# Performance work log

Hardware: AMD Instinct MI355X
Metric: run time of the kernel (lower is better)

The kernel has to match this reference:

```python
import jax, jax.numpy as jnp
from jax import lax

D_MODEL = 1024
BATCH = 1
SEQ = 16384
DEPTH = 1
DEC_BATCH = 16
DEC_SEQ = 32
PAST_LEN = 1024

CHUNK = 64
Q_BLOCK = 128

A_HEADS = 8
A_HEAD_DIM = 64
D_A = A_HEADS * A_HEAD_DIM
DECAY_LORA = 64
AAA_LORA = 64
GATE_LORA = 128
A_COLS = 3 * D_A + DECAY_LORA + AAA_LORA + GATE_LORA
A_SPLITS = (D_A, 2 * D_A, 3 * D_A, 3 * D_A + DECAY_LORA, 3 * D_A + DECAY_LORA + AAA_LORA)
LNX_EPS = A_HEAD_DIM * 1e-5

B_HEADS = 8
Q_LORA = 256
KV_LORA = 128
NOPE_DIM = 64
ROPE_DIM = 32
V_DIM = 64
D_B = B_HEADS * V_DIM
B_COLS = Q_LORA + KV_LORA + ROPE_DIM
ROPE_BASE = 10000.0
ATTN_SCALE = (NOPE_DIM + ROPE_DIM) ** -0.5
RMS_EPS = 1e-6

GATE_COLS = 2 * D_MODEL
N_IN = A_COLS + B_COLS + GATE_COLS

D_FF = -(-8 * D_MODEL // (3 * 256)) * 256
LN_EPS = 1e-5
DN_ALPHA = (2 * DEPTH) ** 0.25
DN_BETA = (8 * DEPTH) ** -0.25


def layer_norm(x, g, b):
    xf = x.astype(jnp.float32)
    mu = jnp.mean(xf, -1, keepdims=True)
    var = jnp.mean(jnp.square(xf - mu), -1, keepdims=True)
    return ((xf - mu) * lax.rsqrt(var + LN_EPS)).astype(x.dtype) * g + b


def rms_norm(x, g):
    xf = x.astype(jnp.float32)
    return (xf * lax.rsqrt(jnp.mean(xf * xf, -1, keepdims=True) + RMS_EPS)).astype(x.dtype) * g


def apply_rope(x, pos):
    half = ROPE_DIM // 2
    inv = ROPE_BASE ** (-jnp.arange(half, dtype=jnp.float32) / half)
    ang = pos.astype(jnp.float32)[:, None] * inv
    shape = (ang.shape[0],) + (1,) * (x.ndim - 3) + (half,)
    cos, sin = jnp.cos(ang).reshape(shape), jnp.sin(ang).reshape(shape)
    x1 = x[..., :half].astype(jnp.float32)
    x2 = x[..., half:].astype(jnp.float32)
    return jnp.concatenate([x1 * cos - x2 * sin, x1 * sin + x2 * cos], -1).astype(x.dtype)


def in_projection(x, w_in):
    p = x @ w_in
    return p[..., :A_COLS], p[..., A_COLS:A_COLS + B_COLS], p[..., A_COLS + B_COLS:]


def wkv_scan(r, w, k, v, aa, bb, s0):
    def step(S, inp):
        r_t, w_t, k_t, v_t, a_t, b_t = inp
        sa = jnp.einsum('bhvk,bhk->bhv', S, a_t)
        S = S * w_t[:, :, None, :] + sa[..., None] * b_t[:, :, None, :] + v_t[..., None] * k_t[:, :, None, :]
        return S, jnp.einsum('bhvk,bhk->bhv', S, r_t)
    xs = tuple(jnp.moveaxis(t, 1, 0) for t in (r, w, k, v, aa, bb))
    s_last, y = lax.scan(step, s0, xs)
    return s_last, jnp.moveaxis(y, 0, 1)


def rwkv_branch(p_a, shift_prev, wkv_prev, mu_shift, w0, w_w2, a0, w_a2, w_g2, k_k, k_a, r_k, lnx_g, lnx_b):
    B, T, _ = p_a.shape
    f32 = jnp.float32
    prev = jnp.concatenate([shift_prev.astype(p_a.dtype), p_a[:, :-1]], axis=1)
    xs = p_a + (prev - p_a) * mu_shift
    r, k, v, wd, ad, gd = jnp.split(xs, A_SPLITS, axis=-1)
    logw = -jax.nn.softplus(-(w0 + jnp.tanh(wd) @ w_w2).astype(f32)) - 0.5
    decay = jnp.exp(-jnp.exp(logw))
    a = jax.nn.sigmoid((a0 + ad @ w_a2).astype(f32))
    g = jax.nn.sigmoid(gd) @ w_g2
    heads = lambda t: t.astype(f32).reshape(B, T, A_HEADS, A_HEAD_DIM)
    kk = heads(k * k_k)
    kk = kk / jnp.maximum(jnp.linalg.norm(kk, axis=-1, keepdims=True), 1e-12)
    a_h = heads(a)
    k_h = heads(k.astype(f32) * (1.0 + (a - 1.0) * k_a.astype(f32)))
    r_h, v_h = heads(r), heads(v)
    s_last, y = wkv_scan(r_h, heads(decay), k_h, v_h, -kk, kk * a_h, wkv_prev.astype(f32))
    mu = jnp.mean(y, -1, keepdims=True)
    var = jnp.mean(jnp.square(y - mu), -1, keepdims=True)
    yn = ((y - mu) * lax.rsqrt(var + LNX_EPS)).reshape(B, T, D_A).astype(p_a.dtype) * lnx_g + lnx_b
    bonus = (jnp.sum(r_h * k_h * r_k.astype(f32), -1, keepdims=True) * v_h).reshape(B, T, D_A)
    out = (yn + bonus.astype(p_a.dtype)) * g
    return out, p_a[:, -1:], s_last.astype(wkv_prev.dtype)


def mla_project(p_b, pos, q_norm_g, w_uq, kv_norm_g):
    B, T, _ = p_b.shape
    cq = rms_norm(p_b[..., :Q_LORA], q_norm_g)
    ckv = rms_norm(p_b[..., Q_LORA:Q_LORA + KV_LORA], kv_norm_g)
    kpe = apply_rope(p_b[..., Q_LORA + KV_LORA:], pos)
    q = (cq @ w_uq).reshape(B, T, B_HEADS, NOPE_DIM + ROPE_DIM)
    return q[..., :NOPE_DIM], apply_rope(q[..., NOPE_DIM:], pos), ckv, kpe


def mla_expand(ckv, w_ukv):
    B, S, _ = ckv.shape
    kv = (ckv @ w_ukv).reshape(B, S, B_HEADS, NOPE_DIM + V_DIM)
    return kv[..., :NOPE_DIM], kv[..., NOPE_DIM:]


def attend(q_nope, q_pe, k_nope, k_pe, v, allowed):
    s = jnp.einsum('bqhd,bkhd->bhqk', q_nope, k_nope) + jnp.einsum('bqhr,bkr->bhqk', q_pe, k_pe)
    s = s.astype(jnp.float32) * ATTN_SCALE
    if allowed is not None:
        s = jnp.where(allowed, s, -jnp.inf)
    p = jax.nn.softmax(s, axis=-1).astype(v.dtype)
    return jnp.einsum('bhqk,bkhd->bqhd', p, v)


def mla_prompt_attention(q_nope, q_pe, k_nope, k_pe, v):
    B, S = q_nope.shape[:2]
    nb = S // Q_BLOCK
    blocks = lambda t: jnp.moveaxis(t.reshape((B, nb, Q_BLOCK) + t.shape[2:]), 1, 0)
    key_chunk = jnp.arange(S) // CHUNK

    def one_block(args):
        i, qn, qp = args
        q_chunk = (i * Q_BLOCK + jnp.arange(Q_BLOCK)) // CHUNK
        allowed = key_chunk[None, :] <= q_chunk[:, None]
        return attend(qn, qp, k_nope, k_pe, v, allowed)

    out = lax.map(one_block, (jnp.arange(nb), blocks(q_nope), blocks(q_pe)))
    return jnp.moveaxis(out, 0, 1).reshape(B, S, D_B)


def merge_and_channel_mix(x, y_a, y_b, g_cols, b_gate, w_o, ln1_g, ln1_b, w_gu, w_down, ln2_g, ln2_b):
    gates = jax.nn.sigmoid(g_cols + b_gate)
    m = gates[..., :D_MODEL] * y_a + gates[..., D_MODEL:] * y_b
    h = layer_norm(DN_ALPHA * x + m @ w_o, ln1_g, ln1_b)
    gu = h @ w_gu
    f = (jax.nn.silu(gu[..., :D_FF]) * gu[..., D_FF:]) @ w_down
    return layer_norm(DN_ALPHA * h + f, ln2_g, ln2_b)


def setup_inputs(seed: int = 0) -> dict:
    key = jax.random.key(seed)
    ks = iter(jax.random.split(key, 48))
    nrm = lambda shape, scale: jax.random.normal(next(ks), shape, jnp.float32) * scale
    return {
        "x_prompt": nrm((BATCH, SEQ, D_MODEL), 1.0),
        "x_sample": nrm((DEC_BATCH, DEC_SEQ, D_MODEL), 1.0),
        "cache_ckv": nrm((DEC_BATCH, PAST_LEN, KV_LORA), 1.0),
        "cache_kpe": nrm((DEC_BATCH, PAST_LEN, ROPE_DIM), 1.0),
        "state_wkv": nrm((DEC_BATCH, A_HEADS, A_HEAD_DIM, A_HEAD_DIM), 0.5),
        "state_shift": nrm((DEC_BATCH, 1, A_COLS), 1.0),
        "w_in": nrm((D_MODEL, N_IN), D_MODEL ** -0.5),
        "mu_shift": jax.random.uniform(next(ks), (A_COLS,), jnp.float32),
        "w0": nrm((D_A,), 0.5) - 0.5,
        "w_w2": nrm((DECAY_LORA, D_A), 0.1 * DECAY_LORA ** -0.5),
        "a0": nrm((D_A,), 0.5),
        "w_a2": nrm((AAA_LORA, D_A), 0.1 * AAA_LORA ** -0.5),
        "w_g2": nrm((GATE_LORA, D_A), GATE_LORA ** -0.5),
        "k_k": 0.85 + nrm((D_A,), 0.05),
        "k_a": 1.0 + nrm((D_A,), 0.05),
        "r_k": nrm((A_HEADS, A_HEAD_DIM), 0.1),
        "lnx_g": 1.0 + nrm((D_A,), 0.05),
        "lnx_b": nrm((D_A,), 0.02),
        "w_pa": nrm((D_A, D_MODEL), D_A ** -0.5),
        "q_norm_g": 1.0 + nrm((Q_LORA,), 0.05),
        "w_uq": nrm((Q_LORA, B_HEADS * (NOPE_DIM + ROPE_DIM)), Q_LORA ** -0.5),
        "kv_norm_g": 1.0 + nrm((KV_LORA,), 0.05),
        "w_ukv": nrm((KV_LORA, B_HEADS * (NOPE_DIM + V_DIM)), KV_LORA ** -0.5),
        "w_pb": nrm((D_B, D_MODEL), D_B ** -0.5),
        "b_gate": nrm((GATE_COLS,), 0.01),
        "w_o": nrm((D_MODEL, D_MODEL), DN_BETA * D_MODEL ** -0.5),
        "ln1_g": 1.0 + nrm((D_MODEL,), 0.05),
        "ln1_b": nrm((D_MODEL,), 0.02),
        "w_gu": nrm((D_MODEL, 2 * D_FF), D_MODEL ** -0.5),
        "w_down": nrm((D_FF, D_MODEL), DN_BETA * D_FF ** -0.5),
        "ln2_g": 1.0 + nrm((D_MODEL,), 0.05),
        "ln2_b": nrm((D_MODEL,), 0.02),
    }


def reference(x_prompt, x_sample, cache_ckv, cache_kpe, state_wkv, state_shift,
              w_in, mu_shift, w0, w_w2, a0, w_a2, w_g2, k_k, k_a, r_k, lnx_g, lnx_b, w_pa,
              q_norm_g, w_uq, kv_norm_g, w_ukv, w_pb,
              b_gate, w_o, ln1_g, ln1_b, w_gu, w_down, ln2_g, ln2_b):
    rwkv_w = (mu_shift, w0, w_w2, a0, w_a2, w_g2, k_k, k_a, r_k, lnx_g, lnx_b)
    tail_w = (b_gate, w_o, ln1_g, ln1_b, w_gu, w_down, ln2_g, ln2_b)

    y_prompt = x_prompt
    ckv_p = kpe_p = wkv_p = shift_p = None
    for _ in range(DEPTH):
        Bp, Tp, _ = y_prompt.shape
        pa, pb, pg = in_projection(y_prompt, w_in)
        shift0 = jnp.zeros((Bp, 1, A_COLS), y_prompt.dtype)
        wkv0 = jnp.zeros((Bp, A_HEADS, A_HEAD_DIM, A_HEAD_DIM), y_prompt.dtype)
        ya_p, shift_p, wkv_p = rwkv_branch(pa, shift0, wkv0, *rwkv_w)
        pos_p = jnp.arange(Tp)
        qn, qp, ckv_p, kpe_p = mla_project(pb, pos_p, q_norm_g, w_uq, kv_norm_g)
        kn, vv = mla_expand(ckv_p, w_ukv)
        yb_p = mla_prompt_attention(qn, qp, kn, kpe_p, vv)
        y_prompt = merge_and_channel_mix(y_prompt, ya_p @ w_pa, yb_p @ w_pb, pg, *tail_w)

    y_sample = x_sample
    ckv_s = kpe_s = wkv_s = shift_s = None
    for _ in range(DEPTH):
        Bs, Ts, _ = y_sample.shape
        pa, pb, pg = in_projection(y_sample, w_in)
        ya_s, shift_s, wkv_s = rwkv_branch(pa, state_shift, state_wkv, *rwkv_w)
        pos_s = PAST_LEN + jnp.arange(Ts)
        qn, qp, ckv_s, kpe_s = mla_project(pb, pos_s, q_norm_g, w_uq, kv_norm_g)
        ckv_all = jnp.concatenate([cache_ckv.astype(ckv_s.dtype), ckv_s], axis=1)
        kpe_all = jnp.concatenate([cache_kpe.astype(kpe_s.dtype), kpe_s], axis=1)
        kn, vv = mla_expand(ckv_all, w_ukv)
        yb_s = attend(qn, qp, kn, kpe_all, vv, None).reshape(Bs, Ts, D_B)
        y_sample = merge_and_channel_mix(y_sample, ya_s @ w_pa, yb_s @ w_pb, pg, *tail_w)

    return (y_prompt, y_sample, ckv_p, kpe_p, wkv_p, shift_p, ckv_s, kpe_s, wkv_s, shift_s)
```

## Files before the change

kernel.hip:

```cpp
#include <hip/hip_runtime.h>
#include <hip/hip_cooperative_groups.h>
#include <cstdio>
#include <cstdint>
namespace cg = cooperative_groups;


#ifndef PROBE_DUP
#define PROBE_DUP -1
#endif
#ifndef MULTI_LAUNCH
#define MULTI_LAUNCH 0
#endif

#define DI __device__ __forceinline__
typedef unsigned short bf16_t;
typedef short bf16x8 __attribute__((ext_vector_type(8)));
typedef short s16x4 __attribute__((ext_vector_type(4)));
typedef float f32x16 __attribute__((ext_vector_type(16)));
typedef float f32x4 __attribute__((ext_vector_type(4)));
typedef float f32x2 __attribute__((ext_vector_type(2)));
typedef unsigned u32x4 __attribute__((ext_vector_type(4)));
typedef unsigned u32x2 __attribute__((ext_vector_type(2)));
typedef __bf16 bf2_t __attribute__((ext_vector_type(2)));

constexpr int NP = 16384, NS = 512, NT = NP + NS;
constexpr int DM = 1024, ACOLS = 1792, BCOLS = 416, PABC = ACOLS + BCOLS  , NIN = 4256;
constexpr int DFF = 2816;
constexpr int PAST = 1024, DSEQ = 32, DB = 16, SKV = PAST + DSEQ  ;
constexpr int NKV = NP + DB * SKV  , NKVP = NKV + 64;
constexpr float DN_ALPHA = 1.189207115002721f;
constexpr float QSCALE = 0.10206207261596575f * 1.4426950408889634f;

constexpr size_t al256(size_t x) { return (x + 255) & ~(size_t)255; }
constexpr size_t O_WIN = 0;
constexpr size_t O_WUQ = O_WIN + al256((size_t)NIN * 1024 * 2);
constexpr size_t O_WUKV = O_WUQ + al256(768 * 256 * 2);
constexpr size_t O_WPA = O_WUKV + al256(1024 * 128 * 2);
constexpr size_t O_WPB = O_WPA + al256(1024 * 512 * 2);
constexpr size_t O_WO = O_WPB + al256(1024 * 512 * 2);
constexpr size_t O_WGU = O_WO + al256(1024 * 1024 * 2);
constexpr size_t O_WDN = O_WGU + al256((size_t)5632 * 1024 * 2);
constexpr size_t O_WW2 = O_WDN + al256((size_t)1024 * 2816 * 2);
constexpr size_t O_WA2 = O_WW2 + al256(512 * 64 * 2);
constexpr size_t O_WG2 = O_WA2 + al256(512 * 64 * 2);
constexpr size_t O_ROPE = O_WG2 + al256(512 * 128 * 2);
constexpr size_t O_CTR = O_ROPE + al256((size_t)NT * 32 * 4);
constexpr size_t O_PAB = O_CTR + 16384;
constexpr size_t SZ_T512 = (size_t)NT * 512 * 2;
constexpr size_t O_SIN = O_PAB + al256((size_t)NT * PABC * 2);
constexpr size_t O_G = O_SIN + 6 * SZ_T512;
constexpr size_t O_RK = O_G + SZ_T512;
constexpr size_t O_KNB = O_RK + al256((size_t)NT * 8 * 4);
constexpr size_t O_KPEB = O_KNB + al256((size_t)8 * NKVP * 64 * 2);
constexpr int SCC = 4, SCL = NP / SCC;
constexpr size_t O_GH = O_KPEB + al256((size_t)NKVP * 32 * 2);
constexpr size_t O_SST = O_GH + 2 * (size_t)8 * SCC * 4096 * 4;
constexpr size_t WS_END = O_SST + (size_t)SCC * 8 * 4096 * 2;
constexpr size_t O_Y = O_PAB;
constexpr size_t O_E = O_Y + SZ_T512;
constexpr size_t O_YB = O_Y + (size_t)NT * 512 * 4;
constexpr size_t O_YA = O_YB + SZ_T512;
constexpr size_t O_H = O_PAB;
constexpr size_t O_M = O_SIN;
constexpr size_t O_Z = O_SIN + (size_t)NT * 1024 * 2;
constexpr size_t O_Z2 = O_PAB + (size_t)NT * 1024 * 2;
constexpr size_t O_ACT = O_SIN;
constexpr size_t OO_XB = 0;
constexpr size_t OO_Q = 0;
constexpr size_t OO_VT = (size_t)NT * 768 * 2;
constexpr size_t F_Y = 0, F_CKVP = (size_t)NT * 1024, F_KPEP = F_CKVP + (size_t)NP * 128, F_WKVP = F_KPEP + (size_t)NP * 32,
                 F_SHP = F_WKVP + 32768, F_CKVS = F_SHP + 1792, F_KPES = F_CKVS + (size_t)NS * 128, F_WKVS = F_KPES + (size_t)NS * 32,
                 F_SHS = F_WKVS + (size_t)DB * 32768;

constexpr int LDS_CTRL = 3 * 49152;
constexpr int LDS_BYTES = LDS_CTRL + 256;
constexpr int NTHREADS = 512;

struct Params {
  const float* in[32];
  float* out;
  unsigned char* ws;
};

DI int tidx() { int t = threadIdx.x; asm volatile("" : "+v"(t)); return t; }
DI unsigned pk2(float a, float b) { f32x2 v = {a, b}; bf2_t r = __builtin_convertvector(v, bf2_t); return __builtin_bit_cast(unsigned, r); }
DI bf16_t f2bf(float a) { return (bf16_t)(pk2(a, 0.f) & 0xffffu); }
DI float bf2f(bf16_t x) { return __uint_as_float(((unsigned)x) << 16); }
DI void unpack8(u32x4 v, float* f) {
#pragma unroll
  for (int j = 0; j < 4; ++j) { f[2 * j] = __uint_as_float(v[j] << 16); f[2 * j + 1] = __uint_as_float(v[j] & 0xffff0000u); }
}
DI u32x4 pack8(const float* f) { u32x4 o; o[0] = pk2(f[0], f[1]); o[1] = pk2(f[2], f[3]); o[2] = pk2(f[4], f[5]); o[3] = pk2(f[6], f[7]); return o; }
DI float sigmoidf_(float x) { return 1.f / (1.f + __expf(-x)); }
DI float dpp_sum16(float x) {
  x += __builtin_bit_cast(float, __builtin_amdgcn_update_dpp(0, __builtin_bit_cast(int, x), 0xB1, 0xF, 0xF, true));
  x += __builtin_bit_cast(float, __builtin_amdgcn_update_dpp(0, __builtin_bit_cast(int, x), 0x4E, 0xF, 0xF, true));
  x += __builtin_bit_cast(float, __builtin_amdgcn_update_dpp(0, __builtin_bit_cast(int, x), 0x141, 0xF, 0xF, true));
  x += __builtin_bit_cast(float, __builtin_amdgcn_update_dpp(0, __builtin_bit_cast(int, x), 0x140, 0xF, 0xF, true));
  return x;
}
DI float sum32(float x) { x = dpp_sum16(x); x += __shfl_xor(x, 16); return x; }
DI float wave_sum(float v) {
#pragma unroll
  for (int o = 1; o < 64; o <<= 1) v += __shfl_xor(v, o);
  return v;
}
DI int crow(int i, int h) { return (i & 3) + 8 * (i >> 2) + 4 * h; }
#define MFMA32(a, b, c) __builtin_amdgcn_mfma_f32_32x32x16_bf16((a), (b), (c), 0, 0, 0)
DI int slot_of_token(int t) { return t < NP ? t : NP + ((t - NP) >> 5) * SKV + PAST + ((t - NP) & 31); }
DI const float* xrow(const Params& p, int t) { return t < NP ? p.in[0] + (size_t)t * DM : p.in[1] + (size_t)(t - NP) * DM; }

DI void conv_T(const float* W, int K, int N, bf16_t* WT, int mode, int gtid, int gsz) {
  const int ntask = (K / 8) * N;
  for (int id = gtid; id < ntask; id += gsz) {
    const int kc = id / N, n = id - kc * N, k0 = kc * 8;
    float f[8];
#pragma unroll
    for (int j = 0; j < 8; ++j) f[j] = W[(size_t)(k0 + j) * N + n];
    if (mode == 2) {
      *(u32x4*)(WT + ((size_t)((n >> 5) * (K >> 4) + (k0 >> 4)) * 64 + ((k0 >> 3) & 1) * 32 + (n & 31)) * 8) = pack8(f);
      continue;
    }
    int row = n;
    if (mode == 1) { const int nt = n >= DFF ? 1 : 0, j = n - nt * DFF; row = 128 * (j >> 6) + 64 * ((j & 63) >> 5) + 32 * nt + (j & 31); }
    *(u32x4*)(WT + (size_t)row * K + k0) = pack8(f);
  }
}
DI void conv_x(const Params& p, bf16_t* XB, int gtid, int gsz) {
  for (int id = gtid; id < NT * 128; id += gsz) {
    const int t = id >> 7, c = (id & 127) * 8;
    const float* src = xrow(p, t) + c;
    f32x4 a = *(const f32x4*)src, b = *(const f32x4*)(src + 4);
    float f[8] = {a[0], a[1], a[2], a[3], b[0], b[1], b[2], b[3]};
    *(u32x4*)(XB + (size_t)t * DM + c) = pack8(f);
  }
}
DI void phase0(const Params& p) {
  const int gtid = blockIdx.x * NTHREADS + tidx(), gsz = gridDim.x * NTHREADS;
  unsigned char* ws = p.ws;
  if (gtid < 64) ((unsigned*)(ws + O_CTR))[gtid] = 0u;
  conv_T(p.in[6], 1024, NIN, (bf16_t*)(ws + O_WIN), 0, gtid, gsz);
  conv_T(p.in[20], 256, 768, (bf16_t*)(ws + O_WUQ), 2, gtid, gsz);
  conv_T(p.in[22], 128, 1024, (bf16_t*)(ws + O_WUKV), 2, gtid, gsz);
  conv_T(p.in[18], 512, 1024, (bf16_t*)(ws + O_WPA), 0, gtid, gsz);
  conv_T(p.in[23], 512, 1024, (bf16_t*)(ws + O_WPB), 0, gtid, gsz);
  conv_T(p.in[25], 1024, 1024, (bf16_t*)(ws + O_WO), 0, gtid, gsz);
  conv_T(p.in[28], 1024, 5632, (bf16_t*)(ws + O_WGU), 1, gtid, gsz);
  conv_T(p.in[29], 2816, 1024, (bf16_t*)(ws + O_WDN), 0, gtid, gsz);
  conv_T(p.in[9], 64, 512, (bf16_t*)(ws + O_WW2), 2, gtid, gsz);
  conv_T(p.in[11], 64, 512, (bf16_t*)(ws + O_WA2), 2, gtid, gsz);
  conv_T(p.in[12], 128, 512, (bf16_t*)(ws + O_WG2), 2, gtid, gsz);
  conv_x(p, (bf16_t*)((unsigned char*)p.out + OO_XB), gtid, gsz);
  float* rope = (float*)(ws + O_ROPE);
  for (int id = gtid; id < NT * 16; id += gsz) {
    const int t = id >> 4, j = id & 15;
    const int pos = t < NP ? t : PAST + ((t - NP) & 31);
    const float inv = (float)exp2(-(double)j * (13.287712379549449 / 16.0));
    const float ang = (float)pos * inv;
    const double x = (double)ang;
    const double n = rint(x * 0.15915494309189535);
    const float red = (float)(x - n * 6.283185307179586);
    rope[t * 32 + j] = __cosf(red);
    rope[t * 32 + 16 + j] = __sinf(red);
  }
  bf16_t* kpeb = (bf16_t*)(ws + O_KPEB);
  for (int id = gtid; id < DB * PAST * 4; id += gsz) {
    const int row = id >> 2, ch = id & 3, b = row >> 10, j = row & 1023;
    const float* src = p.in[3] + (size_t)row * 32 + ch * 8;
    f32x4 a = *(const f32x4*)src, c = *(const f32x4*)(src + 4);
    float f[8] = {a[0], a[1], a[2], a[3], c[0], c[1], c[2], c[3]};
    *(u32x4*)(kpeb + (size_t)(NP + b * SKV + j) * 32 + ch * 8) = pack8(f);
  }
  bf16_t* knb = (bf16_t*)(ws + O_KNB);
  for (int id = gtid; id < 64 * 32; id += gsz) kpeb[(size_t)NKV * 32 + id] = 0;
  for (int id = gtid; id < 8 * 64 * 64; id += gsz) {
    const int h = id >> 12, rem = id & 4095;
    knb[((size_t)h * NKVP + NKV) * 64 + rem] = 0;
  }
}

template <int TM, int TN, bool ZERO = true>
DI void gemm_mainloop(const bf16_t* __restrict__ A, int lda, const bf16_t* __restrict__ Bt, int ldb, int K, int m0, int n0, int nmax,
                      f32x16 (&acc)[TM][TN], unsigned char* lds) {
  constexpr int BM = 128 * TM, BN = 64 * TN, AG = BM / 64, BG = BN / 64, NLD = AG + BG;
  constexpr int ABYTES = BM * 128, STAGE = (BM + BN) * 128;
  static_assert(3 * STAGE <= LDS_CTRL, "lds");
  const int tid = tidx(), wave = __builtin_amdgcn_readfirstlane(tid >> 6), lane = tid & 63, r = lane & 31, h = lane >> 5, wm = wave & 3, wn = wave >> 2;
  const int lrow = lane >> 3, lpos = lane & 7;
  const bf16_t* ap[AG]; const bf16_t* bp[BG];
#pragma unroll
  for (int i = 0; i < AG; ++i) { const int row = (wave * AG + i) * 8 + lrow, c = lpos ^ ((row >> 1) & 7); ap[i] = A + (size_t)(m0 + row) * lda + c * 8; }
#pragma unroll
  for (int i = 0; i < BG; ++i) { const int row = (wave * BG + i) * 8 + lrow, c = lpos ^ ((row >> 1) & 7); int br = n0 + row; br = br < nmax ? br : nmax - 1; bp[i] = Bt + (size_t)br * ldb + c * 8; }
  if (ZERO) {
#pragma unroll
    for (int tm = 0; tm < TM; ++tm)
#pragma unroll
      for (int tn = 0; tn < TN; ++tn)
#pragma unroll
        for (int i = 0; i < 16; ++i) acc[tm][tn][i] = 0.f;
  }
  auto issue = [&](int kt, int stage) {
    unsigned char* sb = lds + stage * STAGE;
#pragma unroll
    for (int i = 0; i < AG; ++i) __builtin_amdgcn_global_load_lds((const unsigned*)(ap[i] + kt * 64), (unsigned*)(sb + (wave * AG + i) * 1024), 16, 0, 0);
#pragma unroll
    for (int i = 0; i < BG; ++i) __builtin_amdgcn_global_load_lds((const unsigned*)(bp[i] + kt * 64), (unsigned*)(sb + ABYTES + (wave * BG + i) * 1024), 16, 0, 0);
  };
  const int swz = (r >> 1) & 7;
  int koff[4];
#pragma unroll
  for (int ks = 0; ks < 4; ++ks) koff[ks] = ((ks * 2 + h) ^ swz) * 16;
  const int a_rd = (wm * 32 * TM + r) * 128, b_rd = ABYTES + (wn * 32 * TN + r) * 128;
  const int nk = K >> 6;
  asm volatile("s_waitcnt vmcnt(0)" ::: "memory");
  issue(0, 0);
  issue(1, 1);
  for (int kt = 0; kt < nk; ++kt) {
    if (kt + 1 < nk) asm volatile("s_waitcnt vmcnt(%0)" ::"n"(NLD) : "memory");
    else asm volatile("s_waitcnt vmcnt(0)" ::: "memory");
    asm volatile("s_waitcnt lgkmcnt(0)" ::: "memory");
    __builtin_amdgcn_s_barrier();
    if (kt + 2 < nk) issue(kt + 2, (kt + 2) % 3);
    const unsigned char* cur = lds + (kt % 3) * STAGE;
#pragma unroll
    for (int ks = 0; ks < 4; ++ks) {
      bf16x8 af[TM], bfr[TN];
#pragma unroll
      for (int tm = 0; tm < TM; ++tm) af[tm] = *(const bf16x8*)(cur + a_rd + tm * 4096 + koff[ks]);
#pragma unroll
      for (int tn = 0; tn < TN; ++tn) bfr[tn] = *(const bf16x8*)(cur + b_rd + tn * 4096 + koff[ks]);
#pragma unroll
      for (int tm = 0; tm < TM; ++tm)
#pragma unroll
        for (int tn = 0; tn < TN; ++tn) acc[tm][tn] = MFMA32(bfr[tn], af[tm], acc[tm][tn]);
    }
  }
  asm volatile("s_waitcnt lgkmcnt(0)" ::: "memory");
  __builtin_amdgcn_s_barrier();
}

template <int TM, int TN, int OUTC, class F>
DI void epilogue_bf16(const f32x16 (&acc)[TM][TN], unsigned char* lds, bf16_t* out, int ldo, int m0, int c0, int cmax, F f) {
  constexpr int BM = 128 * TM, STRIDE = OUTC * 2 + 16, TNO = OUTC / (32 * 2);
  const int tid = tidx(), wave = __builtin_amdgcn_readfirstlane(tid >> 6), lane = tid & 63, r = lane & 31, h = lane >> 5, wm = wave & 3, wn = wave >> 2;
#pragma unroll
  for (int tm = 0; tm < TM; ++tm)
#pragma unroll
    for (int tn = 0; tn < TNO; ++tn)
#pragma unroll
      for (int g = 0; g < 4; ++g) {
        const int rowl = wm * 32 * TM + tm * 32 + r, coll = wn * 32 * TNO + tn * 32 + 8 * g + 4 * h;
        const f32x4 o = f(tm, tn, g, rowl, coll);
        u32x2 w; w[0] = pk2(o[0], o[1]); w[1] = pk2(o[2], o[3]);
        *(u32x2*)(lds + rowl * STRIDE + coll * 2) = w;
      }
  __syncthreads();
  constexpr int CPR = OUTC / 8;
#pragma unroll
  for (int j = 0; j < BM * CPR / NTHREADS; ++j) {
    const int id = tid + NTHREADS * j, row = id / CPR, c = id % CPR;
    if (c0 + c * 8 < cmax) *(u32x4*)(out + (size_t)(m0 + row) * ldo + c0 + c * 8) = *(const u32x4*)(lds + row * STRIDE + c * 16);
  }
  __syncthreads();
}
DI f32x4 acc4(const f32x16& a, int g) { return (f32x4){a[4 * g], a[4 * g + 1], a[4 * g + 2], a[4 * g + 3]}; }

struct TileIter {
  int nM, nN, total, L, Lend, step;
  DI void init(int nM_, int nN_) {
    nM = nM_; nN = nN_; total = nM * nN;
    const int nx = (gridDim.x & 7) == 0 ? 8 : 1, x = blockIdx.x % nx, local = blockIdx.x / nx;
    step = gridDim.x / nx;
    const int per = (total + nx - 1) / nx;
    L = x * per + local; Lend = (x + 1) * per < total ? (x + 1) * per : total;
  }
  DI bool next(int& tmi, int& tni) {
    if (L >= Lend) return false;
    const int fb = nM >> 2, fullcnt = fb * 4 * nN;
    if (L < fullcnt) { const int band = L / (4 * nN), jj = L - band * 4 * nN; tni = jj >> 2; tmi = band * 4 + (jj & 3); }
    else { const int l2 = L - fullcnt, bm = nM & 3; tni = l2 / bm; tmi = fb * 4 + l2 % bm; }
    L += step; return true;
  }
};

DI void phase1(const Params& p, unsigned char* lds) {
  const bf16_t* XB = (const bf16_t*)((unsigned char*)p.out + OO_XB);
  const bf16_t* WT = (const bf16_t*)(p.ws + O_WIN);
  bf16_t* PAB = (bf16_t*)(p.ws + O_PAB);
  constexpr int NMT = NT / 256, NNT = (PABC + 127) / 128;
  const int lane = tidx() & 63, wave = __builtin_amdgcn_readfirstlane(tidx() >> 6), r = lane & 31, h = lane >> 5, wm = wave & 3, wn = wave >> 2;
  TileIter ti; ti.init(NMT, NNT);
  int tmi, tni;
  while (ti.next(tmi, tni)) {
    const int m0 = tmi * 256, n0 = tni * 128;
    f32x16 acc[2][2];
    gemm_mainloop<2, 2>(XB, DM, WT, DM, DM, m0, n0, PABC, acc, lds);
    if (m0 + 256 > NP - 1 && n0 < ACOLS) {
#pragma unroll
      for (int tm = 0; tm < 2; ++tm) {
        const int row = m0 + wm * 64 + tm * 32 + r;
// ... 527 lines not shown
        sa = dpp_sum16(sa);
        s = s * w4 + (sa * b4 + vk);
        float y = (s[0] * r4[0] + s[2] * r4[2]) + (s[1] * r4[1] + s[3] * r4[3]);
        y = dpp_sum16(y);
        ysel = (c == (t & 15)) ? y : ysel;
        if ((t & 15) == 15) yp[(size_t)(t - 15) * 512] = f2bf(ysel);
      }
#undef SC_LOAD
    }
    if (more) lstore((ci + 1) & 1);
    __syncthreads();
  }
  *(f32x4*)(state_out + vrow * 64 + 4 * c) = s;
}

constexpr int Q_PSCAN = 8 * (2 + 4 * (SCC - 1)), Q_PATT = 512, Q_SATT = 128, Q_SSCAN = 256, Q_TOTAL = Q_PSCAN + Q_PATT + Q_SATT + Q_SSCAN;
DI void phase3(const Params& p, unsigned char* lds) {
  volatile int* s_itemp = (volatile int*)(lds + LDS_CTRL);
  unsigned* ctr = (unsigned*)(p.ws + O_CTR);
  float* Gb = (float*)(p.ws + O_GH);
  float* Hb = Gb + (size_t)8 * SCC * 4096;
  bf16_t* Y = (bf16_t*)(p.ws + O_Y);
  bf16_t* E = (bf16_t*)(p.ws + O_E);
  for (;;) {
    if (tidx() == 0) *s_itemp = (int)atomicAdd(ctr, 1u);
    __syncthreads();
    const int item = *s_itemp;
    __syncthreads();
    if (item >= Q_TOTAL) break;
    if (item < Q_PSCAN) {
      const int hd = item / (2 + 4 * (SCC - 1)), j = item % (2 + 4 * (SCC - 1));
      if (j < 2) scan_job(p, lds, hd, j, 0, SCL, 0, nullptr, true, Y, Hb + ((size_t)hd * SCC) * 4096);
      else {
        const int jj = j - 2, c = 1 + jj / 4, k = jj % 4;
        if (k < 2) scan_job(p, lds, hd, k, c * SCL, SCL, 0, nullptr, true, Y, Hb + ((size_t)hd * SCC + c) * 4096);
        else scan_job(p, lds, hd, k - 2, c * SCL, SCL, 2, nullptr, false, E, Gb + ((size_t)hd * SCC + c) * 4096);
      }
    } else if (item < Q_PSCAN + Q_PATT) {
      const int k = item - Q_PSCAN, qb = 63 - (k >> 3), hd = k & 7;
      attn_item(p, lds, hd, qb * 256, 8, 0, qb * 4 + 4, (qb * 4 + 4) * 64, true);
    } else if (item < Q_PSCAN + Q_PATT + Q_SATT) {
      const int k = item - Q_PSCAN - Q_PATT, b = k >> 3, hd = k & 7;
      attn_item(p, lds, hd, NP + b * 32, 1, NP + b * SKV, 17, SKV, false);
    } else {
      const int k = item - Q_PSCAN - Q_PATT - Q_SATT, b = k >> 4, hd = (k & 15) >> 1, rg = k & 1;
      scan_job(p, lds, hd, rg, NP + b * 32, 32, 1, p.in[4] + ((size_t)b * 8 + hd) * 4096, true, Y, p.out + F_WKVS + ((size_t)b * 8 + hd) * 4096);
    }
  }
}

DI void phase3b(const Params& p, unsigned char* lds) {
  if (blockIdx.x >= 8) return;
  const int hd = blockIdx.x, tid = tidx();
  const float* Gb = (const float*)(p.ws + O_GH);
  const float* Hb = Gb + (size_t)8 * SCC * 4096;
  bf16_t* SST = (bf16_t*)(p.ws + O_SST);
  float* S = (float*)lds;
  float* Gs = S + 64 * 65;
  const int v = tid >> 3, k0 = (tid & 7) * 8;
  float cur[8];
#pragma unroll
  for (int j = 0; j < 8; ++j) cur[j] = Hb[((size_t)hd * SCC) * 4096 + v * 64 + k0 + j];
  for (int c = 1; c < SCC; ++c) {
    __syncthreads();
#pragma unroll
    for (int j = 0; j < 8; ++j) { S[v * 65 + k0 + j] = cur[j]; Gs[v * 64 + k0 + j] = Gb[((size_t)hd * SCC + c) * 4096 + v * 64 + k0 + j]; }
    *(u32x4*)(SST + ((size_t)c * 8 + hd) * 4096 + v * 64 + k0) = pack8(cur);
    __syncthreads();
    float o[8];
#pragma unroll
    for (int j = 0; j < 8; ++j) o[j] = Hb[((size_t)hd * SCC + c) * 4096 + v * 64 + k0 + j];
    for (int i = 0; i < 64; ++i) {
      const float sv = S[v * 65 + i];
      const f32x4 g0 = *(const f32x4*)(Gs + i * 64 + k0), g1 = *(const f32x4*)(Gs + i * 64 + k0 + 4);
      o[0] += sv * g0[0]; o[1] += sv * g0[1]; o[2] += sv * g0[2]; o[3] += sv * g0[3];
      o[4] += sv * g1[0]; o[5] += sv * g1[1]; o[6] += sv * g1[2]; o[7] += sv * g1[3];
    }
#pragma unroll
    for (int j = 0; j < 8; ++j) cur[j] = o[j];
  }
  float* dst = p.out + F_WKVP + (size_t)hd * 4096 + v * 64 + k0;
  *(f32x4*)dst = (f32x4){cur[0], cur[1], cur[2], cur[3]};
  *(f32x4*)(dst + 4) = (f32x4){cur[4], cur[5], cur[6], cur[7]};
}

DI void phase4a(const Params& p) {
  const int tid = tidx(), lane = tid & 63, r = lane & 31, hh = lane >> 5;
  const int gw = (blockIdx.x * NTHREADS + tid) >> 6, ngw = (gridDim.x * NTHREADS) >> 6;
  const bf16_t* Y = (const bf16_t*)(p.ws + O_Y);
  const bf16_t* E = (const bf16_t*)(p.ws + O_E);
  const bf16_t* SST = (const bf16_t*)(p.ws + O_SST);
  const bf16_t* SV = (const bf16_t*)(p.ws + O_SIN) + 2 * (size_t)NT * 512;
  const bf16_t* G = (const bf16_t*)(p.ws + O_G);
  const float* RK = (const float*)(p.ws + O_RK);
  bf16_t* YA = (bf16_t*)(p.ws + O_YA);
  for (int task = gw; task < (NT / 32) * 8; task += ngw) {
    const int tile = task >> 3, hd = task & 7, t0 = tile * 32, t = t0 + r;
    f32x16 acc[2];
#pragma unroll
    for (int i = 0; i < 16; ++i) { acc[0][i] = 0.f; acc[1][i] = 0.f; }
    const int c = t0 < NP ? t0 / SCL : 0;
    if (c >= 1) {
      const bf16_t* sst = SST + ((size_t)c * 8 + hd) * 4096;
#pragma unroll
      for (int ks = 0; ks < 4; ++ks) {
        const bf16x8 bv = *(const bf16x8*)(E + (size_t)t * 512 + hd * 64 + ks * 16 + hh * 8);
#pragma unroll
        for (int mt = 0; mt < 2; ++mt) {
          const bf16x8 av = *(const bf16x8*)(sst + (mt * 32 + r) * 64 + ks * 16 + hh * 8);
          acc[mt] = MFMA32(av, bv, acc[mt]);
        }
      }
    }
    float sum = 0.f;
#pragma unroll
    for (int mt = 0; mt < 2; ++mt)
#pragma unroll
      for (int g = 0; g < 4; ++g) {
        const u32x2 yv = *(const u32x2*)(Y + (size_t)t * 512 + hd * 64 + mt * 32 + 8 * g + 4 * hh);
        acc[mt][4 * g] += __uint_as_float(yv[0] << 16); acc[mt][4 * g + 1] += __uint_as_float(yv[0] & 0xffff0000u);
        acc[mt][4 * g + 2] += __uint_as_float(yv[1] << 16); acc[mt][4 * g + 3] += __uint_as_float(yv[1] & 0xffff0000u);
        sum += (acc[mt][4 * g] + acc[mt][4 * g + 1]) + (acc[mt][4 * g + 2] + acc[mt][4 * g + 3]);
      }
    sum += __shfl_xor(sum, 32);
    const float mean = sum * (1.f / 64.f);
    float sq = 0.f;
#pragma unroll
    for (int mt = 0; mt < 2; ++mt)
#pragma unroll
      for (int i = 0; i < 16; ++i) { const float d = acc[mt][i] - mean; sq += d * d; }
    sq += __shfl_xor(sq, 32);
    const float rstd = rsqrtf(sq * (1.f / 64.f) + 64e-5f);
    const float bon = RK[(size_t)t * 8 + hd];
#pragma unroll
    for (int mt = 0; mt < 2; ++mt)
#pragma unroll
      for (int g = 0; g < 4; ++g) {
        const int c0 = hd * 64 + mt * 32 + 8 * g + 4 * hh;
        const size_t o = (size_t)t * 512 + c0;
        const f32x4 lg = *(const f32x4*)(p.in[16] + c0), lb = *(const f32x4*)(p.in[17] + c0);
        const u32x2 vv = *(const u32x2*)(SV + o), gg = *(const u32x2*)(G + o);
        const float vf[4] = {__uint_as_float(vv[0] << 16), __uint_as_float(vv[0] & 0xffff0000u), __uint_as_float(vv[1] << 16), __uint_as_float(vv[1] & 0xffff0000u)};
        const float gf[4] = {__uint_as_float(gg[0] << 16), __uint_as_float(gg[0] & 0xffff0000u), __uint_as_float(gg[1] << 16), __uint_as_float(gg[1] & 0xffff0000u)};
        float ov[4];
#pragma unroll
        for (int j = 0; j < 4; ++j) ov[j] = ((acc[mt][4 * g + j] - mean) * rstd * lg[j] + lb[j] + bon * vf[j]) * gf[j];
        u32x2 w; w[0] = pk2(ov[0], ov[1]); w[1] = pk2(ov[2], ov[3]);
        *(u32x2*)(YA + o) = w;
      }
  }
  conv_x(p, (bf16_t*)((unsigned char*)p.out + OO_XB), blockIdx.x * NTHREADS + tidx(), gridDim.x * NTHREADS);
}

DI void phase4(const Params& p, unsigned char* lds) {
  const bf16_t* XB = (const bf16_t*)((unsigned char*)p.out + OO_XB);
  const bf16_t* WIN = (const bf16_t*)(p.ws + O_WIN);
  const bf16_t* YA = (const bf16_t*)(p.ws + O_YA);
  const bf16_t* YB = (const bf16_t*)(p.ws + O_YB);
  bf16_t* M = (bf16_t*)(p.ws + O_M);
  constexpr int NMT = NT / 128, NNT = 8;
  const int lane = tidx() & 63, wave = __builtin_amdgcn_readfirstlane(tidx() >> 6), r = lane & 31, h = lane >> 5, wm = wave & 3, wn = wave >> 2;
  TileIter ti; ti.init(NMT, NNT);
  int tmi, tni;
  while (ti.next(tmi, tni)) {
    const int m0 = tmi * 128, n0 = tni * 128;
    f32x16 accg[1][2], accv[1][2], macc[1][2];
    gemm_mainloop<1, 2>(XB, DM, WIN + (size_t)PABC * DM, DM, DM, m0, n0, 1024, accg, lds);
    gemm_mainloop<1, 2>(YA, 512, (const bf16_t*)(p.ws + O_WPA), 512, 512, m0, n0, 1024, accv, lds);
#pragma unroll
    for (int tn = 0; tn < 2; ++tn)
#pragma unroll
      for (int g = 0; g < 4; ++g) {
        const f32x4 bg = *(const f32x4*)(p.in[24] + n0 + wn * 64 + tn * 32 + 8 * g + 4 * h);
#pragma unroll
        for (int j = 0; j < 4; ++j) macc[0][tn][4 * g + j] = sigmoidf_(accg[0][tn][4 * g + j] + bg[j]) * accv[0][tn][4 * g + j];
      }
    gemm_mainloop<1, 2>(XB, DM, WIN + (size_t)(PABC + 1024) * DM, DM, DM, m0, n0, 1024, accg, lds);
    gemm_mainloop<1, 2>(YB, 512, (const bf16_t*)(p.ws + O_WPB), 512, 512, m0, n0, 1024, accv, lds);
    epilogue_bf16<1, 2, 128>(macc, lds, M, DM, m0, n0, DM, [&](int tm, int tn, int g, int, int coll) {
      const f32x4 bg = *(const f32x4*)(p.in[24] + 1024 + n0 + coll);
      f32x4 o;
#pragma unroll
      for (int j = 0; j < 4; ++j) o[j] = macc[0][tn][4 * g + j] + sigmoidf_(accg[0][tn][4 * g + j] + bg[j]) * accv[0][tn][4 * g + j];
      return o;
    });
  }
}

template <int TM>
DI void p5_tile(const Params& p, unsigned char* lds, int m0, int n0) {
  const bf16_t* M = (const bf16_t*)(p.ws + O_M);
  bf16_t* Z = (bf16_t*)(p.ws + O_Z);
  f32x16 acc[TM][2];
  gemm_mainloop<TM, 2>(M, DM, (const bf16_t*)(p.ws + O_WO), DM, DM, m0, n0, 1024, acc, lds);
  epilogue_bf16<TM, 2, 128>(acc, lds, Z, DM, m0, n0, DM, [&](int tm, int tn, int g, int rowl, int coll) {
    const f32x4 xv = *(const f32x4*)(xrow(p, m0 + rowl) + n0 + coll);
    return xv * DN_ALPHA + acc4(acc[tm][tn], g);
  });
}
DI bool small_tile_of_block(int& m0, int& n0) {
  const int j = blockIdx.x >> 3;
  if (gridDim.x != 256 || (blockIdx.x & 7) != (j & 7)) return false;
  m0 = NP + (j >> 3) * 128; n0 = (j & 7) * 128; return true;
}
DI void phase5(const Params& p, unsigned char* lds) {
  if (gridDim.x == 256) {
    TileIter ti; ti.init(NP / 256, 8);
    int tmi, tni;
    while (ti.next(tmi, tni)) p5_tile<2>(p, lds, tmi * 256, tni * 128);
    int m0, n0;
    if (small_tile_of_block(m0, n0)) p5_tile<1>(p, lds, m0, n0);
  } else {
    TileIter ti; ti.init(NT / 256, 8);
    int tmi, tni;
    while (ti.next(tmi, tni)) p5_tile<2>(p, lds, tmi * 256, tni * 128);
  }
}
template <bool OUT_BF16>
DI void ln_rows(const bf16_t* src, const float* g, const float* b, bf16_t* dst16, float* dst32) {
  const int gw = (blockIdx.x * NTHREADS + tidx()) >> 6, ngw = (gridDim.x * NTHREADS) >> 6, lane = tidx() & 63;
  for (int t = gw; t < NT; t += ngw) {
    const u32x4* xr = (const u32x4*)(src + (size_t)t * DM) + lane;
    float v[16]; float s = 0.f;
#pragma unroll
    for (int j = 0; j < 2; ++j) { unpack8(xr[64 * j], v + 8 * j); }
#pragma unroll
    for (int j = 0; j < 16; ++j) s += v[j];
    const float mean = wave_sum(s) * (1.f / DM);
    float s2 = 0.f;
#pragma unroll
    for (int j = 0; j < 16; ++j) { v[j] -= mean; s2 += v[j] * v[j]; }
    const float rstd = rsqrtf(wave_sum(s2) * (1.f / DM) + 1e-5f);
#pragma unroll
    for (int j = 0; j < 2; ++j) {
      const int c = 8 * lane + 512 * j;
      const f32x4 g0 = *(const f32x4*)(g + c), g1 = *(const f32x4*)(g + c + 4), b0 = *(const f32x4*)(b + c), b1 = *(const f32x4*)(b + c + 4);
      float o[8];
#pragma unroll
      for (int q = 0; q < 4; ++q) { o[q] = v[8 * j + q] * rstd * g0[q] + b0[q]; o[4 + q] = v[8 * j + 4 + q] * rstd * g1[q] + b1[q]; }
      if (OUT_BF16) *(u32x4*)(dst16 + (size_t)t * DM + c) = pack8(o);
      else { *(f32x4*)(dst32 + (size_t)t * DM + c) = (f32x4){o[0], o[1], o[2], o[3]}; *(f32x4*)(dst32 + (size_t)t * DM + c + 4) = (f32x4){o[4], o[5], o[6], o[7]}; }
    }
  }
}

DI void phase6(const Params& p, unsigned char* lds) {
  const bf16_t* H = (const bf16_t*)(p.ws + O_H);
  bf16_t* ACT = (bf16_t*)(p.ws + O_ACT);
  constexpr int NMT = NT / 256, NNT = 5632 / 128;
  TileIter ti; ti.init(NMT, NNT);
  int tmi, tni;
  while (ti.next(tmi, tni)) {
    const int m0 = tmi * 256, n0 = tni * 128;
    f32x16 acc[2][2];
    gemm_mainloop<2, 2>(H, DM, (const bf16_t*)(p.ws + O_WGU), DM, DM, m0, n0, 5632, acc, lds);
    epilogue_bf16<2, 2, 64>(acc, lds, ACT, DFF, m0, tni * 64, DFF, [&](int tm, int, int g, int, int) {
      f32x4 o;
#pragma unroll
      for (int j = 0; j < 4; ++j) { const float gte = acc[tm][0][4 * g + j], up = acc[tm][1][4 * g + j]; o[j] = gte * sigmoidf_(gte) * up; }
      return o;
    });
  }
}
template <int TM>
DI void p7_tile(const Params& p, unsigned char* lds, int m0, int n0) {
  const bf16_t* H = (const bf16_t*)(p.ws + O_H);
  const bf16_t* ACT = (const bf16_t*)(p.ws + O_ACT);
  bf16_t* Z2 = (bf16_t*)(p.ws + O_Z2);
  f32x16 acc[TM][2];
  gemm_mainloop<TM, 2>(ACT, DFF, (const bf16_t*)(p.ws + O_WDN), DFF, DFF, m0, n0, 1024, acc, lds);
  epilogue_bf16<TM, 2, 128>(acc, lds, Z2, DM, m0, n0, DM, [&](int tm, int tn, int g, int rowl, int coll) {
    const u32x2 hv = *(const u32x2*)(H + (size_t)(m0 + rowl) * DM + n0 + coll);
    const f32x4 hf = {__uint_as_float(hv[0] << 16), __uint_as_float(hv[0] & 0xffff0000u), __uint_as_float(hv[1] << 16), __uint_as_float(hv[1] & 0xffff0000u)};
    return hf * DN_ALPHA + acc4(acc[tm][tn], g);
  });
}
DI void phase7(const Params& p, unsigned char* lds) {
  if (gridDim.x == 256) {
    TileIter ti; ti.init(NP / 256, 8);
    int tmi, tni;
    while (ti.next(tmi, tni)) p7_tile<2>(p, lds, tmi * 256, tni * 128);
    int m0, n0;
    if (small_tile_of_block(m0, n0)) p7_tile<1>(p, lds, m0, n0);
  } else {
    TileIter ti; ti.init(NT / 256, 8);
    int tmi, tni;
    while (ti.next(tmi, tni)) p7_tile<2>(p, lds, tmi * 256, tni * 128);
  }
}

DI void run_phase(const Params& p, unsigned char* lds, int ph) {
  switch (ph) {
    case 0: phase0(p); break;
    case 1: phase1(p, lds); break;
    case 2: phase2(p, lds); break;
    case 3: phase3(p, lds); break;
    case 4: phase4a(p); break;
    case 5: phase4(p, lds); break;
    case 6: phase5(p, lds); break;
    case 7: ln_rows<true>((const bf16_t*)(p.ws + O_Z), p.in[26], p.in[27], (bf16_t*)(p.ws + O_H), nullptr); break;
    case 8: phase6(p, lds); break;
    case 9: phase7(p, lds); break;
    case 11: phase3b(p, lds); break;
    case 10: ln_rows<false>((const bf16_t*)(p.ws + O_Z2), p.in[30], p.in[31], nullptr, p.out + F_Y); break;
  }
}
constexpr int NPHASES = 11;

DI unsigned ctl_ld(unsigned* p) { return __hip_atomic_load(p, __ATOMIC_RELAXED, __HIP_MEMORY_SCOPE_AGENT); }
DI unsigned ctl_add(unsigned* p, unsigned v) { return __hip_atomic_fetch_add(p, v, __ATOMIC_RELAXED, __HIP_MEMORY_SCOPE_AGENT); }
DI void xbar(unsigned* ctl, unsigned x, unsigned nloc, unsigned nx, unsigned k) {
  asm volatile("s_waitcnt vmcnt(0)" ::: "memory");
  __syncthreads();
  if (threadIdx.x == 0) {
    const unsigned old = ctl_add(&ctl[(24 + x) * 64], 1u);
    if (old + 1u == k * nloc) {
      __builtin_amdgcn_fence(__ATOMIC_RELEASE, "agent");
      asm volatile("s_waitcnt vmcnt(0)" ::: "memory");
      ctl_add(&ctl[40 * 64], 1u);
    }
    while (ctl_ld(&ctl[40 * 64]) < k * nx) __builtin_amdgcn_s_sleep(1);
    __builtin_amdgcn_fence(__ATOMIC_ACQUIRE, "agent");
    asm volatile("s_waitcnt vmcnt(0)" ::: "memory");
  }
  __syncthreads();
}

__global__ void __launch_bounds__(NTHREADS) mega_kernel(Params p) {
  extern __shared__ __attribute__((aligned(16))) unsigned char lds[];
  volatile unsigned* s_bar = (volatile unsigned*)(lds + LDS_CTRL + 16);
  cg::grid_group grid = cg::this_grid();
  unsigned* ctl = (unsigned*)(p.ws + O_CTR);
  const unsigned x = (unsigned)__builtin_amdgcn_s_getreg((3 << 11) | 20) & 0xFu;
  if (threadIdx.x == 0) ctl_add(&ctl[(8 + x) * 64], 1u);
  run_phase(p, lds, 0); grid.sync();
  if (threadIdx.x == 0) {
    unsigned nx = 0;
    for (int i = 0; i < 16; ++i) nx += ctl_ld(&ctl[(8 + i) * 64]) != 0u ? 1u : 0u;
    s_bar[0] = ctl_ld(&ctl[(8 + x) * 64]); s_bar[1] = nx;
  }
  __syncthreads();
  const unsigned nloc = __builtin_amdgcn_readfirstlane(s_bar[0]), nx = __builtin_amdgcn_readfirstlane(s_bar[1]);
  run_phase(p, lds, 1); xbar(ctl, x, nloc, nx, 1);
  run_phase(p, lds, 2); xbar(ctl, x, nloc, nx, 2);
  run_phase(p, lds, 3); xbar(ctl, x, nloc, nx, 3);
  run_phase(p, lds, 11); xbar(ctl, x, nloc, nx, 4);
  run_phase(p, lds, 4); xbar(ctl, x, nloc, nx, 5);
  run_phase(p, lds, 5); xbar(ctl, x, nloc, nx, 6);
  run_phase(p, lds, 6); xbar(ctl, x, nloc, nx, 7);
  run_phase(p, lds, 7); xbar(ctl, x, nloc, nx, 8);
  run_phase(p, lds, 8); xbar(ctl, x, nloc, nx, 9);
  run_phase(p, lds, 9); xbar(ctl, x, nloc, nx, 10);
  run_phase(p, lds, 10);
}
template <int PH> __global__ void __launch_bounds__(NTHREADS) phase_kernel(Params p) {
  extern __shared__ __attribute__((aligned(16))) unsigned char lds[];
  run_phase(p, lds, PH);
}
template <int PH> static void launch_phase(const Params& p, int grid, hipStream_t stream) {
  (void)hipFuncSetAttribute((const void*)phase_kernel<PH>, hipFuncAttributeMaxDynamicSharedMemorySize, LDS_BYTES);
  hipLaunchKernelGGL(phase_kernel<PH>, dim3(grid), dim3(NTHREADS), LDS_BYTES, stream, p);
}

extern "C" void kernel_launch(void* const* d_in, const int* in_sizes, int n_in, void* d_out, int out_size, void* d_ws, size_t ws_size, hipStream_t stream) {
  static int grid_blocks = 0;
  if (grid_blocks == 0) {
    if (n_in != 32 || ws_size < WS_END) { fprintf(stderr, "kernel_launch: unexpected n_in %d or ws_size %zu (< %zu)\n", n_in, ws_size, (size_t)WS_END); grid_blocks = -1; return; }
    int dev = 0, cus = 0, per_cu = 0;
    (void)hipGetDevice(&dev);
    (void)hipDeviceGetAttribute(&cus, hipDeviceAttributeMultiprocessorCount, dev);
#if MULTI_LAUNCH
    per_cu = 1;
#else
    (void)hipFuncSetAttribute((const void*)mega_kernel, hipFuncAttributeMaxDynamicSharedMemorySize, LDS_BYTES);
    (void)hipOccupancyMaxActiveBlocksPerMultiprocessor(&per_cu, (const void*)mega_kernel, NTHREADS, LDS_BYTES);
#endif
    if (per_cu < 1) { fprintf(stderr, "kernel_launch: occupancy query gave %d\n", per_cu); grid_blocks = -1; return; }
    grid_blocks = cus;
  }
  if (grid_blocks < 0) return;
  Params p{};
  for (int i = 0; i < 32; ++i) p.in[i] = (const float*)d_in[i];
  p.out = (float*)d_out;
  p.ws = (unsigned char*)d_ws;
#if MULTI_LAUNCH
  launch_phase<0>(p, grid_blocks, stream); launch_phase<1>(p, grid_blocks, stream); launch_phase<2>(p, grid_blocks, stream); launch_phase<3>(p, grid_blocks, stream); launch_phase<11>(p, grid_blocks, stream);
  launch_phase<4>(p, grid_blocks, stream); launch_phase<5>(p, grid_blocks, stream); launch_phase<6>(p, grid_blocks, stream); launch_phase<7>(p, grid_blocks, stream);
  launch_phase<8>(p, grid_blocks, stream); launch_phase<9>(p, grid_blocks, stream); launch_phase<10>(p, grid_blocks, stream);
#else
  (void)hipMemsetAsync((unsigned char*)d_ws + O_CTR, 0, 16384, stream);
  void* args[] = {&p};
  hipError_t e = hipLaunchCooperativeKernel((void*)mega_kernel, dim3(grid_blocks), dim3(NTHREADS), args, LDS_BYTES, stream);
  if (e != hipSuccess) fprintf(stderr, "cooperative launch failed: %s (grid %d)\n", hipGetErrorString(e), grid_blocks);
#endif
}
```

Baseline: 1.878 ms.

## Transpose weights through LDS and fuse gate-merge GEMMs into one accumulator chain

Weight conversion to bf16 transposed layout now stages 64x32 blocks through per-wave LDS scratch, so global reads are coalesced along N and the bf16 writes along K. The branch-merge phase is restructured: it uses 256-row tiles plus the small-tile scheme, and computes the B-branch gated product first. It then folds the A-branch gate into the accumulator, scaling by 1+exp so the YA GEMM accumulates on top. This drops the separate macc accumulator and gives better tile reuse, at the cost of some numeric risk from the rescaling trick and a gemm_mainloop variant that does not zero its accumulator.

```diff
diff --git a/kernel.hip b/kernel.hip
--- a/kernel.hip
+++ b/kernel.hip
@@ -126,6 +126,29 @@
     *(u32x4*)(WT + (size_t)row * K + k0) = pack8(f);
   }
 }
+DI void conv_T_lds(const float* W, int K, int N, bf16_t* WT, int mode, unsigned char* lds, int gw, int ngw, int wave, int lane) {
+  float* scr = (float*)(lds + wave * (64 * 33 * 4));
+  const int nblk = N >> 5, nitem = (K >> 6) * nblk;
+  for (int item = gw; item < nitem; item += ngw) {
+    const int kb = item / nblk, nb = item - kb * nblk, k0 = kb * 64, n0 = nb * 32;
+#pragma unroll 8
+    for (int i = 0; i < 32; ++i) { const int kk = 2 * i + (lane >> 5); scr[kk * 33 + (lane & 31)] = W[(size_t)(k0 + kk) * N + n0 + (lane & 31)]; }
+    asm volatile("s_waitcnt lgkmcnt(0)" ::: "memory");
+    const int c = lane & 7;
+#pragma unroll
+    for (int j = 0; j < 4; ++j) {
+      const int nl = (lane >> 3) + 8 * j;
+      const float* sp = scr + (8 * c) * 33 + nl;
+      float f[8];
+#pragma unroll
+      for (int q = 0; q < 8; ++q) f[q] = sp[q * 33];
+      int row = n0 + nl;
+      if (mode == 1) { const int nt = row >= DFF ? 1 : 0, jj = row - nt * DFF; row = 128 * (jj >> 6) + 64 * ((jj & 63) >> 5) + 32 * nt + (jj & 31); }
+      *(u32x4*)(WT + (size_t)row * K + k0 + 8 * c) = pack8(f);
+    }
+    asm volatile("s_waitcnt lgkmcnt(0)" ::: "memory");
+  }
+}
 DI void conv_x(const Params& p, bf16_t* XB, int gtid, int gsz) {
   for (int id = gtid; id < NT * 128; id += gsz) {
     const int t = id >> 7, c = (id & 127) * 8;
@@ -135,18 +158,19 @@
     *(u32x4*)(XB + (size_t)t * DM + c) = pack8(f);
   }
 }
-DI void phase0(const Params& p) {
-  const int gtid = blockIdx.x * NTHREADS + tidx(), gsz = gridDim.x * NTHREADS;
+DI void phase0(const Params& p, unsigned char* lds) {
+  const int tid0 = tidx(), gtid = blockIdx.x * NTHREADS + tid0, gsz = gridDim.x * NTHREADS;
+  const int wave0 = __builtin_amdgcn_readfirstlane(tid0 >> 6), lane0 = tid0 & 63, gw = blockIdx.x * 8 + wave0, ngw = gridDim.x * 8;
   unsigned char* ws = p.ws;
   if (gtid < 64) ((unsigned*)(ws + O_CTR))[gtid] = 0u;
-  conv_T(p.in[6], 1024, NIN, (bf16_t*)(ws + O_WIN), 0, gtid, gsz);
+  conv_T_lds(p.in[6], 1024, NIN, (bf16_t*)(ws + O_WIN), 0, lds, gw, ngw, wave0, lane0);
   conv_T(p.in[20], 256, 768, (bf16_t*)(ws + O_WUQ), 2, gtid, gsz);
   conv_T(p.in[22], 128, 1024, (bf16_t*)(ws + O_WUKV), 2, gtid, gsz);
-  conv_T(p.in[18], 512, 1024, (bf16_t*)(ws + O_WPA), 0, gtid, gsz);
-  conv_T(p.in[23], 512, 1024, (bf16_t*)(ws + O_WPB), 0, gtid, gsz);
-  conv_T(p.in[25], 1024, 1024, (bf16_t*)(ws + O_WO), 0, gtid, gsz);
-  conv_T(p.in[28], 1024, 5632, (bf16_t*)(ws + O_WGU), 1, gtid, gsz);
-  conv_T(p.in[29], 2816, 1024, (bf16_t*)(ws + O_WDN), 0, gtid, gsz);
+  conv_T_lds(p.in[18], 512, 1024, (bf16_t*)(ws + O_WPA), 0, lds, gw, ngw, wave0, lane0);
+  conv_T_lds(p.in[23], 512, 1024, (bf16_t*)(ws + O_WPB), 0, lds, gw, ngw, wave0, lane0);
+  conv_T_lds(p.in[25], 1024, 1024, (bf16_t*)(ws + O_WO), 0, lds, gw, ngw, wave0, lane0);
+  conv_T_lds(p.in[28], 1024, 5632, (bf16_t*)(ws + O_WGU), 1, lds, gw, ngw, wave0, lane0);
+  conv_T_lds(p.in[29], 2816, 1024, (bf16_t*)(ws + O_WDN), 0, lds, gw, ngw, wave0, lane0);
   conv_T(p.in[9], 64, 512, (bf16_t*)(ws + O_WW2), 2, gtid, gsz);
   conv_T(p.in[11], 64, 512, (bf16_t*)(ws + O_WA2), 2, gtid, gsz);
   conv_T(p.in[12], 128, 512, (bf16_t*)(ws + O_WG2), 2, gtid, gsz);
@@ -980,38 +1004,63 @@
   conv_x(p, (bf16_t*)((unsigned char*)p.out + OO_XB), blockIdx.x * NTHREADS + tidx(), gridDim.x * NTHREADS);
 }
 
-DI void phase4(const Params& p, unsigned char* lds) {
+DI bool small_tile_of_block(int& m0, int& n0) {
+  const int j = blockIdx.x >> 3;
+  if (gridDim.x != 256 || (blockIdx.x & 7) != (j & 7)) return false;
+  m0 = NP + (j >> 3) * 128; n0 = (j & 7) * 128; return true;
+}
+template <int TM>
+DI void p4_tile(const Params& p, unsigned char* lds, int m0, int n0) {
   const bf16_t* XB = (const bf16_t*)((unsigned char*)p.out + OO_XB);
   const bf16_t* WIN = (const bf16_t*)(p.ws + O_WIN);
   const bf16_t* YA = (const bf16_t*)(p.ws + O_YA);
   const bf16_t* YB = (const bf16_t*)(p.ws + O_YB);
   bf16_t* M = (bf16_t*)(p.ws + O_M);
-  constexpr int NMT = NT / 128, NNT = 8;
-  const int lane = tidx() & 63, wave = __builtin_amdgcn_readfirstlane(tidx() >> 6), r = lane & 31, h = lane >> 5, wm = wave & 3, wn = wave >> 2;
-  TileIter ti; ti.init(NMT, NNT);
-  int tmi, tni;
-  while (ti.next(tmi, tni)) {
-    const int m0 = tmi * 128, n0 = tni * 128;
-    f32x16 accg[1][2], accv[1][2], macc[1][2];
-    gemm_mainloop<1, 2>(XB, DM, WIN + (size_t)PABC * DM, DM, DM, m0, n0, 1024, accg, lds);
-    gemm_mainloop<1, 2>(YA, 512, (const bf16_t*)(p.ws + O_WPA), 512, 512, m0, n0, 1024, accv, lds);
-#pragma unroll
-    for (int tn = 0; tn < 2; ++tn)
-#pragma unroll
-      for (int g = 0; g < 4; ++g) {
-        const f32x4 bg = *(const f32x4*)(p.in[24] + n0 + wn * 64 + tn * 32 + 8 * g + 4 * h);
-#pragma unroll
-        for (int j = 0; j < 4; ++j) macc[0][tn][4 * g + j] = sigmoidf_(accg[0][tn][4 * g + j] + bg[j]) * accv[0][tn][4 * g + j];
-      }
-    gemm_mainloop<1, 2>(XB, DM, WIN + (size_t)(PABC + 1024) * DM, DM, DM, m0, n0, 1024, accg, lds);
-    gemm_mainloop<1, 2>(YB, 512, (const bf16_t*)(p.ws + O_WPB), 512, 512, m0, n0, 1024, accv, lds);
-    epilogue_bf16<1, 2, 128>(macc, lds, M, DM, m0, n0, DM, [&](int tm, int tn, int g, int, int coll) {
-      const f32x4 bg = *(const f32x4*)(p.in[24] + 1024 + n0 + coll);
-      f32x4 o;
-#pragma unroll
-      for (int j = 0; j < 4; ++j) o[j] = macc[0][tn][4 * g + j] + sigmoidf_(accg[0][tn][4 * g + j] + bg[j]) * accv[0][tn][4 * g + j];
-      return o;
-    });
+  const int tid = tidx(), lane = tid & 63, h = lane >> 5, wn = __builtin_amdgcn_readfirstlane(tid >> 6) >> 2;
+  f32x16 accg[TM][2], accv[TM][2];
+  gemm_mainloop<TM, 2>(YB, 512, (const bf16_t*)(p.ws + O_WPB), 512, 512, m0, n0, 1024, accv, lds);
+  gemm_mainloop<TM, 2>(XB, DM, WIN + (size_t)(PABC + 1024) * DM, DM, DM, m0, n0, 1024, accg, lds);
+#pragma unroll
+  for (int tn = 0; tn < 2; ++tn)
+#pragma unroll
+    for (int g = 0; g < 4; ++g) {
+      const f32x4 bg = *(const f32x4*)(p.in[24] + 1024 + n0 + wn * 64 + tn * 32 + 8 * g + 4 * h);
+#pragma unroll
+      for (int tm = 0; tm < TM; ++tm)
+#pragma unroll
+        for (int j = 0; j < 4; ++j) accv[tm][tn][4 * g + j] *= sigmoidf_(accg[tm][tn][4 * g + j] + bg[j]);
+      __builtin_amdgcn_sched_barrier(0);
+    }
+  gemm_mainloop<TM, 2>(XB, DM, WIN + (size_t)PABC * DM, DM, DM, m0, n0, 1024, accg, lds);
+#pragma unroll
+  for (int tn = 0; tn < 2; ++tn)
+#pragma unroll
+    for (int g = 0; g < 4; ++g) {
+      const f32x4 bg = *(const f32x4*)(p.in[24] + n0 + wn * 64 + tn * 32 + 8 * g + 4 * h);
+#pragma unroll
+      for (int tm = 0; tm < TM; ++tm)
+#pragma unroll
+        for (int j = 0; j < 4; ++j) {
+          const float e = __expf(-(accg[tm][tn][4 * g + j] + bg[j]));
+          accv[tm][tn][4 * g + j] *= (1.f + e);
+          accg[tm][tn][4 * g + j] = 1.f / (1.f + e);
+        }
+      __builtin_amdgcn_sched_barrier(0);
+    }
+  gemm_mainloop<TM, 2, false>(YA, 512, (const bf16_t*)(p.ws + O_WPA), 512, 512, m0, n0, 1024, accv, lds);
+  epilogue_bf16<TM, 2, 128>(accv, lds, M, DM, m0, n0, DM, [&](int tm, int tn, int g, int, int) { return acc4(accg[tm][tn], g) * acc4(accv[tm][tn], g); });
+}
+DI void phase4(const Params& p, unsigned char* lds) {
+  if (gridDim.x == 256) {
+    TileIter ti; ti.init(NP / 256, 8);
+    int tmi, tni;
+    while (ti.next(tmi, tni)) p4_tile<2>(p, lds, tmi * 256, tni * 128);
+    int m0, n0;
+    if (small_tile_of_block(m0, n0)) p4_tile<1>(p, lds, m0, n0);
+  } else {
+    TileIter ti; ti.init(NT / 128, 8);
+    int tmi, tni;
+    while (ti.next(tmi, tni)) p4_tile<1>(p, lds, tmi * 128, tni * 128);
   }
 }
 
@@ -1025,11 +1074,6 @@
     const f32x4 xv = *(const f32x4*)(xrow(p, m0 + rowl) + n0 + coll);
     return xv * DN_ALPHA + acc4(acc[tm][tn], g);
   });
-}
-DI bool small_tile_of_block(int& m0, int& n0) {
-  const int j = blockIdx.x >> 3;
-  if (gridDim.x != 256 || (blockIdx.x & 7) != (j & 7)) return false;
-  m0 = NP + (j >> 3) * 128; n0 = (j & 7) * 128; return true;
 }
 DI void phase5(const Params& p, unsigned char* lds) {
   if (gridDim.x == 256) {
@@ -1119,7 +1163,7 @@
 
 DI void run_phase(const Params& p, unsigned char* lds, int ph) {
   switch (ph) {
-    case 0: phase0(p); break;
+    case 0: phase0(p, lds); break;
     case 1: phase1(p, lds); break;
     case 2: phase2(p, lds); break;
     case 3: phase3(p, lds); break;
```

Result: no change. 1.852 ms (-1.3%).
